# Performance work log

Hardware: AMD Instinct MI355X
Metric: run time of the kernel (lower is better)

Reference implementation:

```python
import jax, jax.numpy as jnp
from jax import lax
import numpy as np

D_MODEL = 1024
BATCH = 4
SEQ = 8192
DEPTH = 2

HEAD_DIM = 64
FOX_HEADS = 8
RET_HEADS = 8
FOX_WIDTH = FOX_HEADS * HEAD_DIM
RET_WIDTH = RET_HEADS * HEAD_DIM
EVEN_MIX_WIDTH = FOX_WIDTH + RET_WIDTH
FOX_Q_BLOCK = 128
RET_CHUNK = 128
EVEN_SIZES = (FOX_WIDTH, FOX_WIDTH, FOX_WIDTH, FOX_HEADS, RET_WIDTH, RET_WIDTH, RET_WIDTH, EVEN_MIX_WIDTH)
EVEN_IN = sum(EVEN_SIZES)
EVEN_SPLITS = tuple(int(v) for v in np.cumsum(EVEN_SIZES)[:-1])
NSA_HEADS = 16
NSA_KV_GROUPS = 4
NSA_HEADS_PER_GROUP = NSA_HEADS // NSA_KV_GROUPS
NSA_WIDTH = NSA_HEADS * HEAD_DIM
NSA_KV_WIDTH = NSA_KV_GROUPS * HEAD_DIM
N_BRANCH = 3
CMP_BLOCK = 32
CMP_STRIDE = 16
CMP_HIDDEN = 256
SLC_BLOCK = 64
SLC_TOPK = 16
WINDOW = 512
NSA_Q_BLOCK = 64
ODD_SIZES = (NSA_WIDTH,) + (NSA_KV_WIDTH,) * 6 + (NSA_HEADS * N_BRANCH, NSA_WIDTH)
ODD_IN = sum(ODD_SIZES)
ODD_SPLITS = tuple(int(v) for v in np.cumsum(ODD_SIZES)[:-1])

RMS_EPS = 1e-6
GN_EPS = 1e-5
NEG = -1e30
FORCE_BONUS = 1e6


def rms_norm(x, g):
    xf = x.astype(jnp.float32)
    y = xf * lax.rsqrt(jnp.mean(xf * xf, axis=-1, keepdims=True) + RMS_EPS)
    return (y * g.astype(jnp.float32)).astype(x.dtype)


def masked_softmax(s, mask):
    s = jnp.where(mask, s, NEG)
    p = jax.nn.softmax(s, axis=-1)
    return jnp.where(mask, p, 0.0)


def alibi_slopes(n):
    return jnp.asarray(2.0 ** (-8.0 * (np.arange(n) + 1) / n), jnp.float32)


def fox_attention(q, k, v, f_logit):
    B, S, H, d = q.shape
    nb = S // FOX_Q_BLOCK
    scale = d ** -0.5
    c = jnp.cumsum(jax.nn.log_sigmoid(f_logit.astype(jnp.float32)), axis=1)
    c_h = c.transpose(0, 2, 1)
    kh = k.transpose(0, 2, 1, 3)
    vh = v.transpose(0, 2, 1, 3)
    qb = q.reshape(B, nb, FOX_Q_BLOCK, H, d).transpose(1, 0, 3, 2, 4)
    cb = c.reshape(B, nb, FOX_Q_BLOCK, H).transpose(1, 0, 3, 2)
    key_pos = jnp.arange(S)

    def block(args):
        qi, ci, bi = args
        t = bi * FOX_Q_BLOCK + jnp.arange(FOX_Q_BLOCK)
        s = jnp.einsum('bhqd,bhkd->bhqk', qi, kh).astype(jnp.float32) * scale
        s = s + ci[..., None] - c_h[:, :, None, :]
        p = masked_softmax(s, key_pos[None, :] <= t[:, None])
        return jnp.einsum('bhqk,bhkd->bhqd', p.astype(vh.dtype), vh)

    o = lax.map(block, (qb, cb, jnp.arange(nb)))
    return o.transpose(1, 0, 3, 2, 4).reshape(B, S, H, d)


def retention_decays(n_heads, chunk):
    lg = np.log(1.0 - 2.0 ** (-5.0 - np.arange(n_heads)))
    i = np.arange(chunk)
    diff = i[:, None] - i[None, :]
    inner = np.where(diff[None] >= 0, np.exp(lg[:, None, None] * np.maximum(diff, 0)[None]), 0.0)
    cross = np.exp(lg[:, None] * (i[None, :] + 1))
    kdec = np.exp(lg[:, None] * (chunk - 1 - i)[None, :])
    cdec = np.exp(lg * chunk)
    return (jnp.asarray(inner, jnp.float32), jnp.asarray(cross, jnp.float32),
            jnp.asarray(kdec, jnp.float32), jnp.asarray(cdec, jnp.float32))


def retention(q, k, v):
    B, S, H, d = q.shape
    n = S // RET_CHUNK
    inner, cross, kdec, cdec = retention_decays(H, RET_CHUNK)

    def chunks(a):
        return a.astype(jnp.float32).reshape(B, n, RET_CHUNK, H, d).transpose(1, 0, 3, 2, 4)

    qc, kc, vc = chunks(q), chunks(k) * (d ** -0.5), chunks(v)

    def step(state, xs):
        qi, ki, vi = xs
        a = jnp.einsum('bhid,bhjd->bhij', qi, ki) * inner
        o = jnp.einsum('bhij,bhje->bhie', a, vi) + jnp.einsum('bhid,bhde->bhie', qi, state) * cross[None, :, :, None]
        state = state * cdec[None, :, None, None] + jnp.einsum('bhjd,bhje->bhde', ki * kdec[None, :, :, None], vi)
        return state, o

    _, o = lax.scan(step, jnp.zeros((B, H, d, d), jnp.float32), (qc, kc, vc))
    o = o.transpose(1, 0, 3, 2, 4).reshape(B, S, H, d)
    mu = jnp.mean(o, axis=-1, keepdims=True)
    var = jnp.mean(jnp.square(o - mu), axis=-1, keepdims=True)
    return ((o - mu) * lax.rsqrt(var + GN_EPS)).reshape(B, S, H * d)


def even_layer(x, norm_g, w_in, b_f, gn_g, w_out):
    B, S, _ = x.shape
    h = rms_norm(x, norm_g)
    u = h @ w_in
    q_f, k_f, v_f, f_l, q_r, k_r, v_r, z = jnp.split(u, EVEN_SPLITS, axis=-1)
    hd = lambda a, n: a.reshape(B, S, n, HEAD_DIM)
    o_f = fox_attention(hd(q_f, FOX_HEADS), hd(k_f, FOX_HEADS), hd(v_f, FOX_HEADS), f_l + b_f)
    o_f = o_f.reshape(B, S, FOX_WIDTH)
    o_r = (retention(hd(q_r, RET_HEADS), hd(k_r, RET_HEADS), hd(v_r, RET_HEADS)) * gn_g).astype(x.dtype)
    y = jnp.concatenate([o_f, o_r], axis=-1) * jax.nn.silu(z)
    return x + y @ w_out


def compress_blocks(a, idx, pe, w1, w2):
    B = a.shape[0]
    nc, l = idx.shape
    ab = a[:, idx] + pe[None, None, :, None, :]
    ab = ab.transpose(0, 1, 3, 2, 4).reshape(B, nc, NSA_KV_GROUPS, l * HEAD_DIM)
    return jax.nn.silu(ab @ w1) @ w2


def nsa_attention(q, kc, vc, ks, vs, kw, vw, gate_logit, pe_k, pe_v, wk1, wk2, wv1, wv2):
    B, S, H, d = q.shape
    G, Hg, QB = NSA_KV_GROUPS, NSA_HEADS_PER_GROUP, NSA_Q_BLOCK
    scale = d ** -0.5
    dtype = q.dtype
    nc = (S - CMP_BLOCK) // CMP_STRIDE + 1
    idx = np.arange(nc)[:, None] * CMP_STRIDE + np.arange(CMP_BLOCK)[None, :]
    cmp_end = jnp.asarray(idx[:, -1], jnp.int32)
    k_cmp = compress_blocks(kc, idx, pe_k, wk1, wk2)
    v_cmp = compress_blocks(vc, idx, pe_v, wv1, wv2)
    ns = S // SLC_BLOCK
    topk = min(SLC_TOPK, ns)
    c0 = np.arange(nc)[:, None] * CMP_STRIDE
    s0 = np.arange(ns)[None, :] * SLC_BLOCK
    overlap = np.clip(np.minimum(c0 + CMP_BLOCK, s0 + SLC_BLOCK) - np.maximum(c0, s0), 0, None)
    cmp_to_slc = jnp.asarray(overlap / CMP_STRIDE, jnp.float32)
    slopes = alibi_slopes(H).reshape(G, Hg)[None, :, :, None, None]
    ks_g = ks.transpose(0, 2, 1, 3)
    vs_g = vs.transpose(0, 2, 1, 3)
    kw_pad = jnp.pad(kw, ((0, 0), (WINDOW, 0), (0, 0), (0, 0)))
    vw_pad = jnp.pad(vw, ((0, 0), (WINDOW, 0), (0, 0), (0, 0)))
    nqb = S // QB
    qb = q.reshape(B, nqb, QB, G, Hg, d).transpose(1, 0, 2, 3, 4, 5)
    gb = gate_logit.reshape(B, nqb, QB, G, Hg, N_BRANCH).transpose(1, 0, 2, 3, 4, 5)
    b_idx = jnp.arange(B)[:, None, None, None]
    g_idx = jnp.arange(G)[None, :, None, None]
    blk = jnp.arange(ns)

    def block(args):
        qi, gi, bi = args
        t = bi * QB + jnp.arange(QB)
        s = jnp.einsum('bqghd,bcgd->bghqc', qi, k_cmp).astype(jnp.float32) * scale
        s = s - slopes * (t[:, None] - cmp_end[None, :]).astype(jnp.float32)
        p_cmp = masked_softmax(s, cmp_end[None, :] <= t[:, None])
        o_cmp = jnp.einsum('bghqc,bcgd->bqghd', p_cmp.astype(dtype), v_cmp)
        imp = p_cmp.sum(axis=2) @ cmp_to_slc
        cur = t // SLC_BLOCK
        valid = blk[None, :] * SLC_BLOCK <= t[:, None]
        forced = (blk[None, :] == 0) | (blk[None, :] == cur[:, None]) | (blk[None, :] == cur[:, None] - 1)
        score = jnp.where(valid, imp + jnp.where(forced, FORCE_BONUS, 0.0), NEG)
        _, sel = lax.top_k(score, topk)
        tok = (sel[..., None] * SLC_BLOCK + jnp.arange(SLC_BLOCK)).reshape(B, G, QB, topk * SLC_BLOCK)
        k_sel = ks_g[b_idx, g_idx, tok]
        v_sel = vs_g[b_idx, g_idx, tok]
        s = jnp.einsum('bqghd,bgqld->bghql', qi, k_sel).astype(jnp.float32) * scale
        s = s - slopes * (t[None, None, :, None] - tok).astype(jnp.float32)[:, :, None]
        p = masked_softmax(s, (tok <= t[None, None, :, None])[:, :, None])
        o_slc = jnp.einsum('bghql,bgqld->bqghd', p.astype(dtype), v_sel)
        start = bi * QB
        k_win = lax.dynamic_slice_in_dim(kw_pad, start, QB + WINDOW, axis=1)
        v_win = lax.dynamic_slice_in_dim(vw_pad, start, QB + WINDOW, axis=1)
        sp = start - WINDOW + jnp.arange(QB + WINDOW)
        wmask = (sp[None, :] <= t[:, None]) & (sp[None, :] > t[:, None] - WINDOW) & (sp[None, :] >= 0)
        s = jnp.einsum('bqghd,bkgd->bghqk', qi, k_win).astype(jnp.float32) * scale
        s = s - slopes * (t[:, None] - sp[None, :]).astype(jnp.float32)
        p = masked_softmax(s, wmask)
        o_win = jnp.einsum('bghqk,bkgd->bqghd', p.astype(dtype), v_win)
        g = jax.nn.sigmoid(gi.astype(jnp.float32)).astype(dtype)
        return g[..., 0:1] * o_cmp + g[..., 1:2] * o_slc + g[..., 2:3] * o_win

    o = lax.map(block, (qb, gb, jnp.arange(nqb)))
    return o.transpose(1, 0, 2, 3, 4, 5).reshape(B, S, H * d)


def odd_layer(x, norm_g, w_in, b_gate, pe_k, pe_v, wk1, wk2, wv1, wv2, w_out):
    B, S, _ = x.shape
    h = rms_norm(x, norm_g)
    u = h @ w_in
    q, kc, vc, ks, vs, kw, vw, gl, z = jnp.split(u, ODD_SPLITS, axis=-1)
    kv = lambda a: a.reshape(B, S, NSA_KV_GROUPS, HEAD_DIM)
    gl = (gl + b_gate).reshape(B, S, NSA_HEADS, N_BRANCH)
    o = nsa_attention(q.reshape(B, S, NSA_HEADS, HEAD_DIM), kv(kc), kv(vc), kv(ks), kv(vs), kv(kw), kv(vw),
                      gl, pe_k, pe_v, wk1, wk2, wv1, wv2)
    return x + (o * jax.nn.silu(z)) @ w_out


def setup_inputs(seed: int = 0) -> dict:
    key = jax.random.key(seed)
    ks = jax.random.split(key, 24)
    ne = (DEPTH + 1) // 2
    no = DEPTH // 2
    nrm = lambda k, shape, sc: jax.random.normal(k, shape, jnp.float32) * sc
    fan_cmp = CMP_BLOCK * HEAD_DIM
    return {
        "x": nrm(ks[0], (BATCH, SEQ, D_MODEL), 1.0),
        "even_norm_g": 1.0 + nrm(ks[1], (ne, D_MODEL), 0.05),
        "even_w_in": nrm(ks[2], (ne, D_MODEL, EVEN_IN), D_MODEL ** -0.5),
        "even_b_f": 1.0 + nrm(ks[3], (ne, FOX_HEADS), 0.1),
        "even_gn_g": 1.0 + nrm(ks[4], (ne, RET_WIDTH), 0.05),
        "even_w_out": nrm(ks[5], (ne, EVEN_MIX_WIDTH, D_MODEL), EVEN_MIX_WIDTH ** -0.5),
        "odd_norm_g": 1.0 + nrm(ks[6], (no, D_MODEL), 0.05),
        "odd_w_in": nrm(ks[7], (no, D_MODEL, ODD_IN), D_MODEL ** -0.5),
        "odd_b_gate": nrm(ks[8], (no, NSA_HEADS * N_BRANCH), 0.1),
        "odd_pe_k": nrm(ks[9], (no, CMP_BLOCK, HEAD_DIM), 0.1),
        "odd_pe_v": nrm(ks[10], (no, CMP_BLOCK, HEAD_DIM), 0.1),
        "odd_wk1": nrm(ks[11], (no, fan_cmp, CMP_HIDDEN), fan_cmp ** -0.5),
        "odd_wk2": nrm(ks[12], (no, CMP_HIDDEN, HEAD_DIM), CMP_HIDDEN ** -0.5),
        "odd_wv1": nrm(ks[13], (no, fan_cmp, CMP_HIDDEN), fan_cmp ** -0.5),
        "odd_wv2": nrm(ks[14], (no, CMP_HIDDEN, HEAD_DIM), CMP_HIDDEN ** -0.5),
        "odd_w_out": nrm(ks[15], (no, NSA_WIDTH, D_MODEL), NSA_WIDTH ** -0.5),
        "final_g": 1.0 + nrm(ks[16], (D_MODEL,), 0.05),
    }


# ... rest of the reference not shown
```

## Files before the change

### kernel.hip

```cpp
#include <hip/hip_runtime.h>
#include <hip/hip_cooperative_groups.h>
#include <stdint.h>
#include <stdio.h>
namespace cg = cooperative_groups;

typedef unsigned short u16;
typedef short bf16x8 __attribute__((ext_vector_type(8)));
typedef short bf16x4 __attribute__((ext_vector_type(4)));
typedef float f32x4 __attribute__((ext_vector_type(4)));

#ifndef ONE_LAUNCH
#define ONE_LAUNCH 1
#endif

#define MTOK 32768
#define SEQ 8192
#define DM 1024
#define LDQ 3072
#define LOG2E 1.4426950408889634f
#define TS 72
#define IMPS 132
#define LDS_BYTES 147520
#define NTHR 512
#define NWAVE 8
// ... 596 lines not shown
    if (lane == 0) red[w] = qs;
    __syncthreads();
    float qmax2 = red[0];
#pragma unroll
    for (int i = 1; i < NWAVE; ++i) qmax2 = fmaxf(qmax2, red[i]);
    const float kmax2 = __uint_as_float(((const uint32_t*)(p.ws + WS_KMAX))[h]);
    const float T2 = 2.f * scale2 * sqrtf(qmax2 * kmax2) * 1.001f + 48.f;
    const float cfirst2 = cfr[qblk * 128] * LOG2E;
    int i_lo = 0;
    for (int base = qblk * 2 - 1; base >= 0; base -= 64) {
      const int ti = base - lane;
      bool skip = false;
      if (ti >= 0) skip = (cfirst2 - cfr[ti * 64 + 63] * LOG2E) < -T2;
      const unsigned long long bal = __ballot(skip);
      if (bal) { i_lo = base - (int)__builtin_ctzll(bal) + 1; break; }
    }
    uint4 rk0, rv0;
    TILE_LD(rk, ksrc + (size_t)i_lo * 64 * LDQ, LDQ); TILE_LD(rv, vsrc + i_lo * 64, MTOK);
    TILE_ST(lds + (i_lo & 1) * (128 * TS), rk); TILE_STV(lds + (i_lo & 1) * (128 * TS) + 64 * TS, rv);
    __syncthreads();
    for (int i = i_lo; i < ntiles; ++i) {
      u16* cur = lds + (i & 1) * (128 * TS);
      const bool more = (i + 1 < ntiles);
      if (more) { TILE_LD(rk, ksrc + (size_t)(i + 1) * 64 * LDQ, LDQ); TILE_LD(rv, vsrc + (i + 1) * 64, MTOK); }
      if (i <= iw) {
        const int s0 = i * 64;
        const bool diag = (i == iw);
        f32x4 s[4];
        qk_tile(cur, q, s, l16, gk);
        float xv[4][4];
        float mx = -1e30f;
#pragma unroll
        for (int kt = 0; kt < 4; ++kt) {
          const float4 c4 = *(const float4*)(cfr + s0 + kt * 16 + gk * 4);
          const float ck[4] = {c4.x, c4.y, c4.z, c4.w};
#pragma unroll
          for (int r = 0; r < 4; ++r) {
            float v = fmaf(s[kt][r], scale2, cq2 - ck[r] * LOG2E);
            if (diag && (s0 + kt * 16 + gk * 4 + r > t)) v = -1e30f;
            xv[kt][r] = v; mx = fmaxf(mx, v);
          }
        }
        mx = fmaxf(mx, __shfl_xor(mx, 16)); mx = fmaxf(mx, __shfl_xor(mx, 32));
        const float mnew = fmaxf(m, mx);
        const float alpha = ex2(m - mnew);
        m = mnew;
        const float muse = fmaxf(mnew, -1e20f);
        float rs = 0.f;
#pragma unroll
        for (int kt = 0; kt < 4; ++kt)
#pragma unroll
          for (int r = 0; r < 4; ++r) { xv[kt][r] = ex2(xv[kt][r] - muse); rs += xv[kt][r]; }
        l = l * alpha + rs;
#pragma unroll
        for (int dt = 0; dt < 4; ++dt) o[dt] *= alpha;
        pv_tile(cur + 64 * TS, xv, o, l16, gk);
      }
      if (more) { u16* nxt = lds + ((i + 1) & 1) * (128 * TS); TILE_ST(nxt, rk); TILE_STV(nxt + 64 * TS, rv); }
      __syncthreads();
    }
    {
      float lt = l; lt += __shfl_xor(lt, 16); lt += __shfl_xor(lt, 32);
      const float inv = lt > 0.f ? 1.f / lt : 0.f;
      const size_t mrow = (size_t)(b * SEQ + t);
#pragma unroll
      for (int dt = 0; dt < 4; ++dt) {
        const int col = h * 64 + dt * 16 + gk * 4;
        const uint2 zz = *(const uint2*)(QK + mrow * LDQ + 2048 + col);
        const float z0 = bf2f(zz.x & 0xffff), z1 = bf2f(zz.x >> 16), z2 = bf2f(zz.y & 0xffff), z3 = bf2f(zz.y >> 16);
        uint2 ov;
        ov.x = pack2(o[dt][0] * inv * silu_f(z0), o[dt][1] * inv * silu_f(z1));
        ov.y = pack2(o[dt][2] * inv * silu_f(z2), o[dt][3] * inv * silu_f(z3));
        *(uint2*)(Y + mrow * DM + col) = ov;
      }
    }
  }
}

__device__ __forceinline__ void fox_knorm(const Params& p) {
  const u16* QK = (const u16*)(p.ws + WS_QK);
  uint32_t* km = (uint32_t*)(p.ws + WS_KMAX);
  const int tid = TIDX, lane = tid & 63, wave = tid >> 6;
  float mx = 0.f;
  for (int row = BIDX * NWAVE + wave; row < MTOK; row += gridDim.x * NWAVE) {
    const uint4 v = *(const uint4*)(QK + (size_t)row * LDQ + 512 + lane * 8);
    const float a0 = bf2f(v.x & 0xffff), a1 = bf2f(v.x >> 16), a2 = bf2f(v.y & 0xffff), a3 = bf2f(v.y >> 16);
    const float a4 = bf2f(v.z & 0xffff), a5 = bf2f(v.z >> 16), a6 = bf2f(v.w & 0xffff), a7 = bf2f(v.w >> 16);
    float ss = a0 * a0 + a1 * a1 + a2 * a2 + a3 * a3 + a4 * a4 + a5 * a5 + a6 * a6 + a7 * a7;
    ss += __shfl_xor(ss, 1); ss += __shfl_xor(ss, 2); ss += __shfl_xor(ss, 4);
    mx = fmaxf(mx, ss);
  }
  if ((lane & 7) == 0) atomicMax(&km[lane >> 3], __float_as_uint(mx));
}

__device__ __forceinline__ void fox_scan(const Params& p, float* ldsf) {
  const float* fl = (const float*)(p.ws + WS_FLOG);
  float* cf = (float*)(p.ws + WS_CFOX);
  double* sd = (double*)ldsf;
  const int tid = TIDX;
  for (int bh = BIDX; bh < 32; bh += gridDim.x) {
    const int b = bh >> 3, h = bh & 7;
    const float bf = p.e_bf[h];
    float ls[16];
    double sum = 0.0;
#pragma unroll
    for (int i = 0; i < 16; ++i) {
      const float xx = fl[(size_t)(b * SEQ + tid * 16 + i) * 8 + h] + bf;
      ls[i] = fminf(xx, 0.f) - log1pf(__expf(-fabsf(xx)));
      sum += (double)ls[i];
    }
    __syncthreads();
    sd[tid] = sum;
    __syncthreads();
    double pre = 0.0;
    for (int j = 0; j < tid; ++j) pre += sd[j];
#pragma unroll
    for (int i = 0; i < 16; ++i) { pre += (double)ls[i]; cf[(size_t)bh * SEQ + tid * 16 + i] = (float)pre; }
  }
}

__device__ __forceinline__ void ret_stepA(const Params& p) {
  const u16* VT = (const u16*)(p.ws + WS_VT);
  float* dS = (float*)(p.ws + WS_DS);
  const int tid_ = TIDX, lane = tid_ & 63, w8 = tid_ >> 6, w = w8 & 3, l16 = lane & 15, gk = lane >> 4;
  for (int u2 = BIDX; u2 < 1024; u2 += gridDim.x) {
    const int u = u2 * 2 + (w8 >> 2);
    const int bh = u >> 6, n = u & 63, b = bh >> 3, h = bh & 7;
    const size_t mcol = (size_t)b * SEQ + n * 128;
    f32x4 acc[4];
#pragma unroll
    for (int dt = 0; dt < 4; ++dt) acc[dt] = (f32x4){0.f, 0.f, 0.f, 0.f};
#pragma unroll
    for (int ks = 0; ks < 4; ++ks) {
      bf16x8 af = *(const bf16x8*)(VT + (size_t)(512 + h * 64 + w * 16 + l16) * MTOK + mcol + ks * 32 + gk * 8);
#pragma unroll
      for (int dt = 0; dt < 4; ++dt) {
        bf16x8 bfr = *(const bf16x8*)(VT + (size_t)(1024 + h * 64 + dt * 16 + l16) * MTOK + mcol + ks * 32 + gk * 8);
        acc[dt] = MFMA(af, bfr, acc[dt]);
      }
    }
#pragma unroll
    for (int dt = 0; dt < 4; ++dt)
#pragma unroll
      for (int r = 0; r < 4; ++r) dS[(size_t)u * 4096 + (w * 16 + gk * 4 + r) * 64 + dt * 16 + l16] = acc[dt][r];
  }
}
__device__ __forceinline__ void ret_stepB(const Params& p) {
  const float* dS = (const float*)(p.ws + WS_DS);
  u16* st = (u16*)(p.ws + WS_ST);
  for (int idx = BIDX * NTHR + TIDX; idx < 32 * 4096; idx += gridDim.x * NTHR) {
    const int bh = idx >> 12, ed = idx & 4095, h = bh & 7;
    const float cdec = __expf(log1pf(-exp2f(-5.f - (float)h)) * 128.f);
    float s = 0.f;
#pragma unroll 8
    for (int n = 0; n < 64; ++n) {
      const size_t a = (size_t)(bh * 64 + n) * 4096 + ed;
      st[a] = f2bf(s);
      s = s * cdec + dS[a];
    }
  }
}
__device__ __forceinline__ void ret_stepC(const Params& p, u16* lds) {
  const u16* QK = (const u16*)(p.ws + WS_QK);
  const u16* VT = (const u16*)(p.ws + WS_VT);
  const u16* st = (const u16*)(p.ws + WS_ST);
  u16* Y = (u16*)(p.ws + WS_Y);
  const int tid = TIDX, lane = tid & 63, w = tid >> 6, l16 = lane & 15, gk = lane >> 4;
  for (int u = BIDX; u < 2048; u += gridDim.x) {
    const int bh = u >> 6, n = u & 63, b = bh >> 3, h = bh & 7;
    const size_t m0 = (size_t)b * SEQ + n * 128;
    const float lg2 = log1pf(-exp2f(-5.f - (float)h)) * LOG2E;
    __syncthreads();
    {
      uint4 r0;
      TILE_LD(r, QK + m0 * LDQ + 1536 + h * 64, LDQ); TILE_ST(lds, r);
      TILE_LD(r, VT + (size_t)(512 + h * 64) * MTOK + m0, MTOK); TILE_STV(lds + 64 * TS, r);
      TILE_LD(r, QK + (m0 + 64) * LDQ + 1536 + h * 64, LDQ); TILE_ST(lds + 128 * TS, r);
      TILE_LD(r, VT + (size_t)(512 + h * 64) * MTOK + m0 + 64, MTOK); TILE_STV(lds + 192 * TS, r);
      TILE_LD(r, st + (size_t)u * 4096, 64); TILE_ST(lds + 256 * TS, r);
    }
    __syncthreads();
    const int iq = 16 * w + l16;
    const size_t mrow = m0 + iq;
    bf16x8 q[2];
#pragma unroll
    for (int ks = 0; ks < 2; ++ks) q[ks] = *(const bf16x8*)(QK + mrow * LDQ + 1024 + h * 64 + ks * 32 + gk * 8);
    f32x4 o[4];
#pragma unroll
    for (int dt = 0; dt < 4; ++dt) o[dt] = (f32x4){0.f, 0.f, 0.f, 0.f};
#pragma unroll
    for (int dt = 0; dt < 4; ++dt)
#pragma unroll
      for (int ks = 0; ks < 2; ++ks) {
        bf16x8 sf = *(const bf16x8*)(lds + 256 * TS + (dt * 16 + l16) * TS + ks * 32 + gk * 8);
        o[dt] = MFMA(sf, q[ks], o[dt]);
      }
    const float cross = ex2(lg2 * (float)(iq + 1));
#pragma unroll
    for (int dt = 0; dt < 4; ++dt) o[dt] *= cross;
#pragma unroll
    for (int k64 = 0; k64 < 2; ++k64) {
      if (k64 * 64 <= 16 * w + 15) {
        f32x4 s[4];
        qk_tile(lds + k64 * 128 * TS, q, s, l16, gk);
        float pp[4][4];
#pragma unroll
        for (int kt = 0; kt < 4; ++kt)
#pragma unroll
          for (int r = 0; r < 4; ++r) {
            const int j = k64 * 64 + kt * 16 + gk * 4 + r;
            pp[kt][r] = (j <= iq) ? s[kt][r] * 0.125f * ex2(lg2 * (float)(iq - j)) : 0.f;
          }
        pv_tile(lds + k64 * 128 * TS + 64 * TS, pp, o, l16, gk);
      }
    }
    float sm = 0.f;
#pragma unroll
    for (int dt = 0; dt < 4; ++dt) sm += o[dt][0] + o[dt][1] + o[dt][2] + o[dt][3];
    sm += __shfl_xor(sm, 16); sm += __shfl_xor(sm, 32);
    const float mu = sm * (1.f / 64.f);
    float vs = 0.f;
#pragma unroll
    for (int dt = 0; dt < 4; ++dt)
#pragma unroll
      for (int r = 0; r < 4; ++r) { const float d = o[dt][r] - mu; vs += d * d; }
    vs += __shfl_xor(vs, 16); vs += __shfl_xor(vs, 32);
    const float rstd = rsqrtf(vs * (1.f / 64.f) + 1e-5f);
#pragma unroll
    for (int dt = 0; dt < 4; ++dt) {
      const int col = h * 64 + dt * 16 + gk * 4;
      const float4 gg = *(const float4*)(p.e_gn + col);
      const uint2 zz = *(const uint2*)(QK + mrow * LDQ + 2048 + 512 + col);
      const float z0 = bf2f(zz.x & 0xffff), z1 = bf2f(zz.x >> 16), z2 = bf2f(zz.y & 0xffff), z3 = bf2f(zz.y >> 16);
      uint2 ov;
      ov.x = pack2((o[dt][0] - mu) * rstd * gg.x * silu_f(z0), (o[dt][1] - mu) * rstd * gg.y * silu_f(z1));
      ov.y = pack2((o[dt][2] - mu) * rstd * gg.z * silu_f(z2), (o[dt][3] - mu) * rstd * gg.w * silu_f(z3));
      *(uint2*)(Y + mrow * DM + 512 + col) = ov;
    }
  }
}

__device__ __forceinline__ void nsa_tile_interior(const u16* sK, const u16* sV, const bf16x8 (&q)[2], f32x4 (&acc)[4],
                                                  float& m, float& l, float slope2, const float (&sk)[16],
                                                  int t, int pos0, bool lanesel, int lane) {
  const int l16 = lane & 15, gk = lane >> 4;
  const float scale2 = 0.125f * LOG2E;
  f32x4 s[4];
  qk_tile(sK, q, s, l16, gk);
  const float c0 = fmaf(-slope2, (float)(t - pos0 - gk * 4), lanesel ? 0.f : -1e30f);
  float xv[4][4];
  float mx = -1e30f;
#pragma unroll
  for (int kt = 0; kt < 4; ++kt)
#pragma unroll
    for (int r = 0; r < 4; ++r) { xv[kt][r] = fmaf(s[kt][r], scale2, sk[kt * 4 + r]); mx = fmaxf(mx, xv[kt][r]); }
  mx += c0;
  mx = fmaxf(mx, __shfl_xor(mx, 16)); mx = fmaxf(mx, __shfl_xor(mx, 32));
  const float mnew = fmaxf(m, mx);
  const float alpha = ex2(m - mnew);
  m = mnew;
  const float off = c0 - fmaxf(mnew, -1e20f);
  float rs = 0.f;
#pragma unroll
  for (int kt = 0; kt < 4; ++kt)
#pragma unroll
    for (int r = 0; r < 4; ++r) { xv[kt][r] = ex2(xv[kt][r] + off); rs += xv[kt][r]; }
  l = l * alpha + rs;
  if (__any(alpha != 1.f)) {
#pragma unroll
    for (int dt = 0; dt < 4; ++dt) acc[dt] *= alpha;
  }
  pv_tile(sV, xv, acc, l16, gk);
}
template <int BR>
__device__ __forceinline__ void nsa_tile(const u16* sK, const u16* sV, const bf16x8 (&q)[2], f32x4 (&acc)[4],
                                         float& m, float& l, float slope2, float gmul,
                                         int t, int pos0, int pstride, int wl, bool lanesel,
                                         float* imp_row, int jbase, float& carry, int lane, float* imp_scale = nullptr) {
  const int l16 = lane & 15, gk = lane >> 4;
  const float scale2 = 0.125f * LOG2E;
  const unsigned wle = lanesel ? (unsigned)wl : 0u;
  f32x4 s[4];
  qk_tile(sK, q, s, l16, gk);
  float xv[4][4];
  float mx = -1e30f;
#pragma unroll
  for (int kt = 0; kt < 4; ++kt)
#pragma unroll
    for (int r = 0; r < 4; ++r) {
      const int dist = t - (pos0 + (kt * 16 + gk * 4 + r) * pstride);
      const float pen = ((unsigned)dist < wle) ? 0.f : -1e30f;
      const float v = fmaf(s[kt][r], scale2, fmaf(-slope2, (float)dist, pen));
      xv[kt][r] = v; mx = fmaxf(mx, v);
    }
  if (BR != 1) {
    mx = fmaxf(mx, __shfl_xor(mx, 16)); mx = fmaxf(mx, __shfl_xor(mx, 32));
    const float mnew = fmaxf(m, mx);
    const float alpha = ex2(m - mnew);
    m = mnew;
    const float muse = fmaxf(mnew, -1e20f);
    float rs = 0.f;
#pragma unroll
    for (int kt = 0; kt < 4; ++kt)
#pragma unroll
      for (int r = 0; r < 4; ++r) { xv[kt][r] = ex2(xv[kt][r] - muse); rs += xv[kt][r]; }
    l = l * alpha + rs;
    if (BR == 2 || BR == 3) {
#pragma unroll
      for (int dt = 0; dt < 4; ++dt) acc[dt] *= alpha;
    }
    if (BR == 3) {
      float p3[4];
#pragma unroll
      for (int kt = 0; kt < 4; ++kt) {
        p3[kt] = xv[kt][3];
        imp_row[jbase + kt * 4 + gk] = 2.f * (xv[kt][0] + xv[kt][1] + xv[kt][2]) + xv[kt][3];
      }
      const int srcl = (lane + 48) & 63;
      const float carry_s = carry * alpha;
#pragma unroll
      for (int kt = 0; kt < 4; ++kt) {
        const float same = __shfl(p3[kt], srcl);
        const float prev = __shfl(kt > 0 ? p3[kt > 0 ? kt - 1 : 0] : carry_s, srcl);
        imp_row[jbase + kt * 4 + gk] += (gk == 0) ? prev : same;
      }
      carry = p3[3];
      if (gk == 0) *imp_scale = mnew;
    }
    if (BR == 2 || BR == 3) pv_tile(sV, xv, acc, l16, gk);
  } else {
    const float muse = fmaxf(m, -1e20f);
    float p3[4];
#pragma unroll
    for (int kt = 0; kt < 4; ++kt) {
      float pn[4];
#pragma unroll
      for (int r = 0; r < 4; ++r) { pn[r] = ex2(xv[kt][r] - muse) * l; xv[kt][r] = pn[r] * gmul; }
      p3[kt] = pn[3];
      xv[kt][0] = xv[kt][0];
      imp_row[jbase + kt * 4 + gk] = 2.f * (pn[0] + pn[1] + pn[2]) + pn[3];
    }
    const int srcl = (lane + 48) & 63;
#pragma unroll
    for (int kt = 0; kt < 4; ++kt) {
      const float same = __shfl(p3[kt], srcl);
      const float prev = __shfl(kt > 0 ? p3[kt > 0 ? kt - 1 : 0] : carry, srcl);
      imp_row[jbase + kt * 4 + gk] += (gk == 0) ? prev : same;
    }
    carry = p3[3];
    pv_tile(sV, xv, acc, l16, gk);
  }
}

__device__ __forceinline__ void nsa_phase(const Params& p, u16* lds) {
  const u16* U = (const u16*)(p.ws + WS_QK);
  const u16* VT = (const u16*)(p.ws + WS_VT);
  const u16* KC = (const u16*)(p.ws + WS_KCMP);
  const u16* VC = (const u16*)(p.ws + WS_VCMPT);
  const float* GL = (const float*)(p.ws + WS_GL);
  u16* Y = (u16*)(p.ws + WS_Y);
  float* imp = (float*)(lds + 512 * TS);
  uint32_t* umask = (uint32_t*)(imp + 128 * IMPS);
  int* ulist = (int*)(umask + 4);
  const int tid = TIDX, lane = tid & 63, w = tid >> 6, l16 = lane & 15, gk = lane >> 4;
  const int qt = w & 1, hd = w >> 1;
  uint2* totl = (uint2*)imp + 128 + (size_t)w * 256 + lane;
  const int BIG = 1 << 30;
  int* uslot = ulist + 128;
  unsigned* uctr = (unsigned*)(p.ws + WS_KMAX) + 24;
  for (;;) {
    __syncthreads();
    if (tid == 0) uslot[0] = (int)atomicAdd(uctr, 1u);
    __syncthreads();
    const int unit = uslot[0];
    if (unit >= 4096) break;
    const int bg = unit & 15, qh = 255 - (unit >> 4), b = bg >> 2, g = bg & 3;
    const int t0 = qh * 32, qb = t0 >> 6, t = t0 + 16 * qt + l16;
    const size_t mrow = (size_t)b * SEQ + t;
    const int h = g * 4 + hd;
    bf16x8 q[2];
#pragma unroll
    for (int ks = 0; ks < 2; ++ks) q[ks] = *(const bf16x8*)(U + mrow * LDQ + h * 64 + ks * 32 + gk * 8);
    const float slope2 = exp2f(-0.5f * (float)(h + 1)) * LOG2E;
    const float g1 = sigmoid_f(GL[mrow * 48 + h * 3] + p.o_bg[h * 3]);
    float sk[16];
#pragma unroll
    for (int i = 0; i < 16; ++i) sk[i] = slope2 * (float)((i >> 2) * 16 + (i & 3));
    float qn2 = 0.f;
#pragma unroll
    for (int ks = 0; ks < 2; ++ks)
#pragma unroll
      for (int e = 0; e < 8; ++e) { const float v = bf2f((u16)q[ks][e]); qn2 += v * v; }
    qn2 += __shfl_xor(qn2, 16); qn2 += __shfl_xor(qn2, 32);
#pragma unroll
    for (int o2 = 1; o2 <= 8; o2 <<= 1) qn2 = fmaxf(qn2, __shfl_xor(qn2, o2));
    const uint32_t* kmx = (const uint32_t*)(p.ws + WS_KMAX);
    const float sc2 = 0.125f * LOG2E;
    const float T_slc = 2.02f * sc2 * sqrtf(qn2 * __uint_as_float(kmx[8 + g])) + 48.f;
    const float T_win = 2.02f * sc2 * sqrtf(qn2 * __uint_as_float(kmx[12 + g])) + 48.f;
    const float T_cmp = 2.05f * sc2 * sqrtf(qn2 * __uint_as_float(kmx[16 + g])) + 16.f * slope2 + 48.f;
    const int tq0w = t0 + 16 * qt;
    f32x4 acc[4];
    float m = -1e30f, l = 0.f;
#pragma unroll
    for (int dt = 0; dt < 4; ++dt) acc[dt] = (f32x4){0.f, 0.f, 0.f, 0.f};
    __syncthreads();
    for (int i = tid; i < 128 * IMPS; i += NTHR) imp[i] = 0.f;
    if (tid < 4) umask[tid] = 0u;
    float* imp_row = imp + (hd * 32 + 16 * qt + l16) * IMPS;
    float carry = 0.f;
    uint4 rk0, rk1, rk2, rk3, rv0, rv1, rv2, rv3;
    u16* impbase_unused = nullptr; (void)impbase_unused;
#define SLOT(k) (lds + (k) * (128 * TS))
#define LD1(k, kp, ks_, vp, vs_) { rk##k = *(const uint4*)((kp) + (long)(tid >> 3) * (ks_) + (tid & 7) * 8); rv##k = *(const uint4*)((vp) + (long)(tid >> 3) * (vs_) + (tid & 7) * 8); }
#define ST1(k) { *(uint4*)(SLOT(k) + (tid >> 3) * TS + (tid & 7) * 8) = rk##k; TILE_STV_(SLOT(k) + 64 * TS, rv##k) }
    const int ntc = ((t0 >> 4) >> 6) + 1;
    const u16* kcs = KC + (size_t)bg * 512 * 64;
    const u16* vcs = VC + (size_t)bg * 32768;
#define CMP_LD(k, i) if ((i) < ntc) LD1(k, kcs + (size_t)(i) * 64 * 64, 64, vcs + (i) * 64, 512)
    float* mrec = (float*)(uslot + 4) + (w * 16 + l16) * 8;
    {
      const int ngrp = (ntc + 3) >> 2;
      CMP_LD(0, 0) CMP_LD(1, 1) CMP_LD(2, 2) CMP_LD(3, 3)
#pragma unroll 1
      for (int gi = 0; gi < ngrp; ++gi) {
        const int ib = gi * 4;
        __syncthreads();
        if (ib < ntc) ST1(0) if (ib + 1 < ntc) ST1(1) if (ib + 2 < ntc) ST1(2) if (ib + 3 < ntc) ST1(3)
        __syncthreads();
        if (gi + 1 < ngrp) { CMP_LD(0, ib + 4) CMP_LD(1, ib + 5) CMP_LD(2, ib + 6) CMP_LD(3, ib + 7) }
#pragma unroll 1
        for (int k = 0; k < 4; ++k) {
          const int i = ib + k;
          if (i < ntc) {
            const int dmin = tq0w - (16 * (64 * i + 63) + 31);
            if (dmin > 0 && slope2 * (float)dmin > T_cmp) { carry = 0.f; if (gk == 0) mrec[i] = -1e30f; continue; }
            nsa_tile<3>(SLOT(k), SLOT(k) + 64 * TS, q, acc, m, l, slope2, g1, t, 16 * (64 * i) + 31, 16, BIG, true, imp_row, 16 * i, carry, lane, mrec + i);
          }
        }
      }
      float lt = l; lt += __shfl_xor(lt, 16); lt += __shfl_xor(lt, 32);
      const float inv = lt > 0.f ? 1.f / lt : 0.f;
      const float mfin = fmaxf(m, -1e20f);
#pragma unroll 1
      for (int i = 0; i < ntc; ++i) {
        const float f = ex2(fmaxf(mrec[i], -1e20f) - mfin) * inv;
#pragma unroll
        for (int kt = 0; kt < 4; ++kt) imp_row[16 * i + kt * 4 + gk] *= f;
      }
      const float og = g1 * inv;
#pragma unroll
      for (int dt = 0; dt < 4; ++dt) acc[dt] *= og;
    }
    __syncthreads();
    {
      const int qi = w * 4 + gk;
      const int c8 = l16 * 8;
      uint32_t selb = 0u;
      if (qb < 16) {
#pragma unroll
        for (int i = 0; i < 8; ++i) if (c8 + i <= qb) selb |= (1u << i);
      } else {
        float val[8];
        const float* ra = imp + qi * IMPS + c8;
#pragma unroll
        for (int i4 = 0; i4 < 2; ++i4) {
          const float4 v0 = *(const float4*)(ra + 4 * i4);
          const float4 v1 = *(const float4*)(ra + 32 * IMPS + 4 * i4);
          const float4 v2 = *(const float4*)(ra + 64 * IMPS + 4 * i4);
          const float4 v3 = *(const float4*)(ra + 96 * IMPS + 4 * i4);
          val[4 * i4] = ((v0.x + v1.x) + v2.x) + v3.x; val[4 * i4 + 1] = ((v0.y + v1.y) + v2.y) + v3.y;
          val[4 * i4 + 2] = ((v0.z + v1.z) + v2.z) + v3.z; val[4 * i4 + 3] = ((v0.w + v1.w) + v2.w) + v3.w;
        }
#pragma unroll
        for (int i = 0; i < 8; ++i) {
          const int j = c8 + i;
          const bool forced = (j == 0) || (j == qb) || (j == qb - 1);
          if (forced) selb |= (1u << i);
          if (forced || j > qb) val[i] = -1.f;
        }
#pragma unroll 1
        for (int it = 0; it < 13; ++it) {
          float best = -2.f; int bj = 0;
#pragma unroll
          for (int i = 0; i < 8; ++i) {
            const float v = ((selb >> i) & 1u) ? -1.f : val[i];
            if (v > best) { best = v; bj = c8 + i; }
          }
#pragma unroll
          for (int o = 1; o <= 8; o <<= 1) {
            const float ov = __shfl_xor(best, o); const int oj = __shfl_xor(bj, o);
            if (ov > best || (ov == best && oj < bj)) { best = ov; bj = oj; }
          }
          if ((bj >> 3) == l16) selb |= (1u << (bj & 7));
        }
      }
      uint32_t wd = selb << ((l16 & 3) * 8);
      wd |= __shfl_xor(wd, 1); wd |= __shfl_xor(wd, 2);
      __syncthreads();
      uint32_t* selw = (uint32_t*)imp;
      if ((l16 & 3) == 0) selw[qi * 4 + (l16 >> 2)] = wd;
      uint32_t uq = wd; uq |= __shfl_xor(uq, 16); uq |= __shfl_xor(uq, 32);
      if (gk == 0 && (l16 & 3) == 0) atomicOr(&umask[l16 >> 2], uq);
    }
    __syncthreads();
    const uint32_t* selq = (const uint32_t*)imp + (16 * qt + l16) * 4;
    const uint32_t sel0 = selq[0], sel1 = selq[1], sel2 = selq[2], sel3 = selq[3];
    uint32_t wun0 = sel0, wun1 = sel1, wun2 = sel2, wun3 = sel3;
#pragma unroll
    for (int o = 1; o <= 8; o <<= 1) { wun0 |= __shfl_xor(wun0, o); wun1 |= __shfl_xor(wun1, o); wun2 |= __shfl_xor(wun2, o); wun3 |= __shfl_xor(wun3, o); }
    int nsl = 0;
    {
      const uint32_t u0 = umask[0], u1 = umask[1], u2 = umask[2], u3 = umask[3];
      nsl = __popc(u0) + __popc(u1) + __popc(u2) + __popc(u3);
      if (tid < 128) {
        const uint32_t uw = tid < 32 ? u0 : tid < 64 ? u1 : tid < 96 ? u2 : u3;
        if ((uw >> (tid & 31)) & 1u) {
          int pos = __popc(uw & ((1u << (tid & 31)) - 1u));
          if (tid >= 32) pos += __popc(u0);
          if (tid >= 64) pos += __popc(u1);
          if (tid >= 96) pos += __popc(u2);
          ulist[pos] = tid;
        }
      }
    }
    __syncthreads();
#pragma unroll
    for (int dt = 0; dt < 4; ++dt) {
      uint2 o2; o2.x = pack2(acc[dt][0], acc[dt][1]); o2.y = pack2(acc[dt][2], acc[dt][3]);
      totl[dt * 64] = o2;
    }
#pragma unroll 1
    for (int br = 1; br < 3; ++br) {
      m = -1e30f; l = 0.f;
#pragma unroll
      for (int dt = 0; dt < 4; ++dt) acc[dt] = (f32x4){0.f, 0.f, 0.f, 0.f};
      int wfirst = ((t0 - 511) >> 6) << 6; if (wfirst < 0) wfirst = 0;
      const int nt = (br == 1) ? nsl : ((qb * 64 - wfirst) >> 6) + 1;
      const int ngrp = (nt + 3) >> 2;
      const u16* kb = U + (size_t)b * SEQ * LDQ + (br == 1 ? 1536 : 1792) + g * 64;
      const u16* vb = VT + (size_t)((br == 1 ? 0 : 256) + g * 64) * MTOK + (size_t)b * SEQ;
#define SRC_S0(i) ((br == 1) ? ulist[nt - 1 - (i)] * 64 : wfirst + 64 * (nt - 1 - (i)))
#define BR_LD(k, i) if ((i) < nt) { const int s_ = SRC_S0(i); LD1(k, kb + (size_t)s_ * LDQ, LDQ, vb + s_, MTOK) }
      BR_LD(0, 0) BR_LD(1, 1) BR_LD(2, 2) BR_LD(3, 3)
#pragma unroll 1
      for (int gi = 0; gi < ngrp; ++gi) {
        const int ib = gi * 4;
        __syncthreads();
        if (ib < nt) ST1(0) if (ib + 1 < nt) ST1(1) if (ib + 2 < nt) ST1(2) if (ib + 3 < nt) ST1(3)
        __syncthreads();
        if (gi + 1 < ngrp) { BR_LD(0, ib + 4) BR_LD(1, ib + 5) BR_LD(2, ib + 6) BR_LD(3, ib + 7) }
#pragma unroll 1
        for (int k = 0; k < 4; ++k) {
          const int i = ib + k;
          if (i < nt) {
            const int s0 = SRC_S0(i);
            bool wsel = true, ls = true;
            int wl = 512;
            if (br == 1) {
              const int j = s0 >> 6, jw = j >> 5, jb = j & 31;
              const uint32_t ww = jw == 0 ? wun0 : jw == 1 ? wun1 : jw == 2 ? wun2 : wun3;
              const uint32_t sw = jw == 0 ? sel0 : jw == 1 ? sel1 : jw == 2 ? sel2 : sel3;
              wsel = (ww >> jb) & 1u; ls = (sw >> jb) & 1u; wl = BIG;
            }
            if (wsel) {
              const int dminw = tq0w - (s0 + 63);
              if (dminw > 0 && slope2 * (float)dminw > (br == 1 ? T_slc : T_win)) wsel = false;
            }
            if (wsel) {
              const int tq0 = t0 + 16 * qt;
              const bool interior = (s0 + 63 <= tq0) && (br == 1 || s0 + 512 > tq0 + 15);
              if (interior) nsa_tile_interior(SLOT(k), SLOT(k) + 64 * TS, q, acc, m, l, slope2, sk, t, s0, ls, lane);
              else nsa_tile<2>(SLOT(k), SLOT(k) + 64 * TS, q, acc, m, l, slope2, g1, t, s0, 1, wl, ls, imp_row, 0, carry, lane);
            }
          }
        }
      }
      {
        float lt = l; lt += __shfl_xor(lt, 16); lt += __shfl_xor(lt, 32);
        const float gt = sigmoid_f(GL[mrow * 48 + h * 3 + br] + p.o_bg[h * 3 + br]);
        const float sc = lt > 0.f ? gt / lt : 0.f;
#pragma unroll
        for (int dt = 0; dt < 4; ++dt) {
          const uint2 pv = totl[dt * 64];
          const float r0 = bf2f(pv.x & 0xffff) + acc[dt][0] * sc, r1 = bf2f(pv.x >> 16) + acc[dt][1] * sc;
          const float r2 = bf2f(pv.y & 0xffff) + acc[dt][2] * sc, r3 = bf2f(pv.y >> 16) + acc[dt][3] * sc;
          if (br == 1) {
            uint2 o2; o2.x = pack2(r0, r1); o2.y = pack2(r2, r3);
            totl[dt * 64] = o2;
          } else {
            const int col = h * 64 + dt * 16 + gk * 4;
            const uint2 zz = *(const uint2*)(U + mrow * LDQ + 2048 + col);
            const float z0 = bf2f(zz.x & 0xffff), z1 = bf2f(zz.x >> 16), z2 = bf2f(zz.y & 0xffff), z3 = bf2f(zz.y >> 16);
            uint2 ov;
            ov.x = pack2(r0 * silu_f(z0), r1 * silu_f(z1));
            ov.y = pack2(r2 * silu_f(z2), r3 * silu_f(z3));
            *(uint2*)(Y + mrow * DM + col) = ov;
          }
        }
      }
    }
#undef SLOT
#undef LD1
#undef ST1
#undef CMP_LD
#undef SRC_S0
#undef BR_LD
  }
}

__device__ __forceinline__ void final_norm(const Params& p) {
  const int lane = TIDX & 63, wave = TIDX >> 6;
  for (int row = BIDX * NWAVE + wave; row < MTOK; row += gridDim.x * NWAVE) {
    float4* xr = (float4*)(p.out + (size_t)row * DM);
    float4 v[4];
    float ss = 0.f;
#pragma unroll
    for (int i = 0; i < 4; ++i) {
      v[i] = xr[lane + 64 * i];
      ss += v[i].x * v[i].x + v[i].y * v[i].y + v[i].z * v[i].z + v[i].w * v[i].w;
    }
#pragma unroll
    for (int o = 32; o >= 1; o >>= 1) ss += __shfl_xor(ss, o);
    const float rstd = rsqrtf(ss * (1.f / DM) + 1e-6f);
#pragma unroll
    for (int i = 0; i < 4; ++i) {
      const float4 gg = ((const float4*)p.fin_g)[lane + 64 * i];
      xr[lane + 64 * i] = (float4){v[i].x * rstd * gg.x, v[i].y * rstd * gg.y, v[i].z * rstd * gg.z, v[i].w * rstd * gg.w};
    }
  }
}

#define XB_XCNT(j)  (64 * (j))
#define XB_XSUB(j)  (1024 + 64 * (j))
#define XB_XGEN(j)  (2048 + 64 * (j))
#define XB_TOP      3072
#define XB_TOPGEN   3136
#define XB_WORDS    3200
#define LAS __attribute__((address_space(3)))
__device__ __forceinline__ unsigned xb_ld(unsigned* q) { return __hip_atomic_load(q, __ATOMIC_RELAXED, __HIP_MEMORY_SCOPE_AGENT); }
__device__ __forceinline__ unsigned xb_add(unsigned* q, unsigned v) { return __hip_atomic_fetch_add(q, v, __ATOMIC_RELAXED, __HIP_MEMORY_SCOPE_AGENT); }
__device__ __forceinline__ unsigned xb_xcc_id() { return (unsigned)__builtin_amdgcn_s_getreg((3 << 11) | 20) & 0xFu; }
__device__ __forceinline__ void grid_bar(const Params& p, unsigned xcc, volatile unsigned* st) {
  asm volatile("s_waitcnt vmcnt(0)" ::: "memory");
  __syncthreads();
  if (TIDX == 0) {
    unsigned* bar = (unsigned*)(p.ws + WS_BAR);
    __builtin_amdgcn_s_waitcnt(0);
    unsigned nloc = st[0], nx = st[1];
    if (nloc == 0u) {
      const unsigned G = gridDim.x;
      for (;;) {
        unsigned sum = 0u, cnt = 0u, mine = 0u, below = 0u;
#pragma unroll
        for (unsigned j = 0; j < 16; ++j) { const unsigned c = xb_ld(&bar[XB_XCNT(j)]); sum += c; cnt += (c > 0u) ? 1u : 0u; mine = (j == xcc) ? c : mine; below += (j < xcc && c > 0u) ? 1u : 0u; }
        nloc = mine; nx = cnt; st[3] = below;
        if (sum == G) break;
        __builtin_amdgcn_s_sleep(1);
      }
      st[0] = nloc; st[1] = nx;
    }
    const unsigned old = xb_add(&bar[XB_XSUB(xcc)], 1u);
    const unsigned gen = old / nloc;
    if (old + 1u == (gen + 1u) * nloc) {
      __builtin_amdgcn_fence(__ATOMIC_RELEASE, "agent");
      asm volatile("s_waitcnt vmcnt(0)" ::: "memory");
      const unsigned og = xb_add(&bar[XB_TOP], 1u);
      const unsigned tg = og / nx;
      if (og + 1u == (tg + 1u) * nx) xb_add(&bar[XB_TOPGEN], 1u);
      else while (xb_ld(&bar[XB_TOPGEN]) == tg) __builtin_amdgcn_s_sleep(1);
      __builtin_amdgcn_fence(__ATOMIC_ACQUIRE, "agent");
      xb_add(&bar[XB_XGEN(xcc)], 1u);
      asm volatile("s_waitcnt vmcnt(0)" ::: "memory");
    } else {
      while (xb_ld(&bar[XB_XGEN(xcc)]) == gen) __builtin_amdgcn_s_sleep(1);
      __builtin_amdgcn_fence(__ATOMIC_ACQUIRE, "agent");
      asm volatile("s_waitcnt vmcnt(0)" ::: "memory");
    }
  }
  __syncthreads();
}

__device__ __forceinline__ void nsa_knorm(const Params& p) {
  if (BIDX < 64) return;
  const u16* U = (const u16*)(p.ws + WS_QK);
  uint32_t* km = (uint32_t*)(p.ws + WS_KMAX);
  const int tid = TIDX, lane = tid & 63, wave = tid >> 6;
  float mx = 0.f;
  for (int row = (BIDX - 64) * NWAVE + wave; row < MTOK; row += (gridDim.x - 64) * NWAVE) {
    const uint4 v = *(const uint4*)(U + (size_t)row * LDQ + 1536 + lane * 8);
    const float a0 = bf2f(v.x & 0xffff), a1 = bf2f(v.x >> 16), a2 = bf2f(v.y & 0xffff), a3 = bf2f(v.y >> 16);
    const float a4 = bf2f(v.z & 0xffff), a5 = bf2f(v.z >> 16), a6 = bf2f(v.w & 0xffff), a7 = bf2f(v.w >> 16);
    float ss = a0 * a0 + a1 * a1 + a2 * a2 + a3 * a3 + a4 * a4 + a5 * a5 + a6 * a6 + a7 * a7;
    ss += __shfl_xor(ss, 1); ss += __shfl_xor(ss, 2); ss += __shfl_xor(ss, 4);
    mx = fmaxf(mx, ss);
  }
  if ((lane & 7) == 0) atomicMax(&km[8 + (lane >> 3)], __float_as_uint(mx));
}

__global__ void __launch_bounds__(NTHR, 2) mega(Params p_in) {
  Params p = p_in;
  p.pad = __builtin_amdgcn_readfirstlane((int)threadIdx.x >> 6);
  extern __shared__ __attribute__((aligned(16))) unsigned char lds_raw[];
  u16* lds = (u16*)lds_raw;
  const unsigned xcc = xb_xcc_id();
  volatile unsigned* bst = (volatile unsigned*)(lds_raw + 147456);
  if (threadIdx.x < 4) bst[threadIdx.x] = 0u;
  __syncthreads();
  if (p_in.coop && threadIdx.x == 0) bst[2] = xb_add((unsigned*)(p_in.ws + WS_BAR) + XB_XCNT(xcc), 1u);
  __syncthreads();
  cg::grid_group grid = cg::this_grid();
  if (p_in.coop == 2) grid.sync();
#define PH_ON(k) (p.ph_lo <= (k) && (k) <= p.ph_hi)
#define PH_SYNC(k) if (p.coop && p.ph_lo <= (k) && (k) < p.ph_hi) grid_bar(p, xcc, bst);
  if (PH_ON(0)) {
    rms_rows_fl(p, (float*)lds);
    conv_t(p, (u16*)(p.ws + WS_WT0), p.e_win, 1024, 4104, 4352, 0);
    conv_t(p, (u16*)(p.ws + WS_WT1), p.o_win, 1024, 3632, 3840, 1);
    conv_t(p, (u16*)(p.ws + WS_WO0), p.e_wout, 1024, 1024, 1024, 2);
    conv_t(p, (u16*)(p.ws + WS_WO1), p.o_wout, 1024, 1024, 1024, 2);
    conv_t(p, (u16*)(p.ws + WS_W1K), p.o_wk1, 2048, 256, 256, 2);
    conv_t(p, (u16*)(p.ws + WS_W1V), p.o_wv1, 2048, 256, 256, 2);
    conv_t(p, (u16*)(p.ws + WS_W2K), p.o_wk2, 256, 64, 256, 2);
    conv_t(p, (u16*)(p.ws + WS_W2V), p.o_wv2, 256, 64, 256, 2);
    pe_partial(p);
    if (BIDX == 0 && TIDX < 32) ((uint32_t*)(p.ws + WS_KMAX))[TIDX] = 0u;
    for (int i = BIDX * NTHR + TIDX; i < MTOK; i += gridDim.x * NTHR) ((float*)(p.ws + WS_SSQ))[i] = 0.f;
  }
  PH_SYNC(0)
  if (PH_ON(1)) gemm_inproj(p, 0, lds, 0);
  PH_SYNC(1)
  if (PH_ON(2)) {
    fox_scan(p, (float*)lds); ret_stepA(p); fox_knorm(p);
    if (BIDX == gridDim.x - 1) {
      for (int i = TIDX; i < 512; i += NTHR) {
        const float* part = (const float*)(p.ws + WS_PEP);
        float sum = 0.f;
        for (int kc = 0; kc < 16; ++kc) sum += part[((i >> 8) * 16 + kc) * 256 + (i & 255)];
        ((float*)(p.ws + WS_PEB))[i] = sum;
      }
    }
  }
  PH_SYNC(2)
  if (PH_ON(3)) { ret_stepB(p); fox_phase(p, lds); }
  PH_SYNC(3)
  if (PH_ON(4)) ret_stepC(p, lds);
  PH_SYNC(4)
  if (PH_ON(5)) gemm_outproj(p, 0, lds);
  PH_SYNC(5)
  if (PH_ON(7)) gemm_inproj(p, 1, lds, 0);
  PH_SYNC(7)
  if (PH_ON(8)) { gemm_cmp1(p, lds); gemm_inproj(p, 1, lds, 1); nsa_knorm(p); }
  PH_SYNC(8)
  if (PH_ON(10)) nsa_phase(p, lds);
  PH_SYNC(10)
  if (PH_ON(11)) gemm_outproj(p, 1, lds);
  PH_SYNC(11)
  if (PH_ON(12)) final_norm(p);
}

extern "C" void kernel_launch(void* const* d_in, const int* in_sizes, int n_in, void* d_out, int out_size, void* d_ws,
                              size_t ws_size, hipStream_t stream) {
  static int grid_blocks = 0;
  if (!grid_blocks) {
    int dev = 0, cus = 0, per_cu = 0;
    hipGetDevice(&dev);
    hipDeviceGetAttribute(&cus, hipDeviceAttributeMultiprocessorCount, dev);
    hipFuncSetAttribute((const void*)mega, hipFuncAttributeMaxDynamicSharedMemorySize, LDS_BYTES);
    hipOccupancyMaxActiveBlocksPerMultiprocessor(&per_cu, (const void*)mega, NTHR, LDS_BYTES);
    if (per_cu < 1) per_cu = 1;
    if (per_cu > 1) per_cu = 1;
    grid_blocks = cus * per_cu;
    (void)hipGetLastError();
  }
  Params p{};
  p.x = (const float*)d_in[0]; p.e_ng = (const float*)d_in[1]; p.e_win = (const float*)d_in[2];
  p.e_bf = (const float*)d_in[3]; p.e_gn = (const float*)d_in[4]; p.e_wout = (const float*)d_in[5];
  p.o_ng = (const float*)d_in[6]; p.o_win = (const float*)d_in[7]; p.o_bg = (const float*)d_in[8];
  p.o_pek = (const float*)d_in[9]; p.o_pev = (const float*)d_in[10]; p.o_wk1 = (const float*)d_in[11];
  p.o_wk2 = (const float*)d_in[12]; p.o_wv1 = (const float*)d_in[13]; p.o_wv2 = (const float*)d_in[14];
  p.o_wout = (const float*)d_in[15]; p.fin_g = (const float*)d_in[16];
// ... 15 lines not shown
```

Baseline: 2.225 ms.

## Use precomputed softmax max bound in NSA branches, batch scan loads, two-row final norm

For the selected and window branches of NSA, the running softmax max is fixed up front to a bound derived from the query norm and the per-group maximum key norm. This skips the per-tile max reduction, the rescale and the accumulator scaling whenever the bound is small. The retention state scan now loads 16 chunk deltas at once before running the serial recurrence, which exposes memory-level parallelism. The final RMSNorm processes two rows per wave per iteration. The fixed max risks overflow or underflow if the bound is loose, and the two-row loop assumes the row count divides evenly.

```diff
diff --git a/kernel.hip b/kernel.hip
--- a/kernel.hip
+++ b/kernel.hip
@@ -772,11 +772,16 @@
     const int bh = idx >> 12, ed = idx & 4095, h = bh & 7;
     const float cdec = __expf(log1pf(-exp2f(-5.f - (float)h)) * 128.f);
     float s = 0.f;
-#pragma unroll 8
-    for (int n = 0; n < 64; ++n) {
-      const size_t a = (size_t)(bh * 64 + n) * 4096 + ed;
-      st[a] = f2bf(s);
-      s = s * cdec + dS[a];
+#pragma unroll 1
+    for (int n0 = 0; n0 < 64; n0 += 16) {
+      float d[16];
+#pragma unroll
+      for (int k = 0; k < 16; ++k) d[k] = dS[(size_t)(bh * 64 + n0 + k) * 4096 + ed];
+#pragma unroll
+      for (int k = 0; k < 16; ++k) {
+        st[(size_t)(bh * 64 + n0 + k) * 4096 + ed] = f2bf(s);
+        s = s * cdec + d[k];
+      }
     }
   }
 }
@@ -862,7 +867,7 @@
 
 __device__ __forceinline__ void nsa_tile_interior(const u16* sK, const u16* sV, const bf16x8 (&q)[2], f32x4 (&acc)[4],
                                                   float& m, float& l, float slope2, const float (&sk)[16],
-                                                  int t, int pos0, bool lanesel, int lane) {
+                                                  int t, int pos0, bool lanesel, int lane, bool fixm) {
   const int l16 = lane & 15, gk = lane >> 4;
   const float scale2 = 0.125f * LOG2E;
   f32x4 s[4];
@@ -874,6 +879,17 @@
   for (int kt = 0; kt < 4; ++kt)
 #pragma unroll
     for (int r = 0; r < 4; ++r) { xv[kt][r] = fmaf(s[kt][r], scale2, sk[kt * 4 + r]); mx = fmaxf(mx, xv[kt][r]); }
+  if (fixm) {
+    const float offf = c0 - m;
+    float rsf = 0.f;
+#pragma unroll
+    for (int kt = 0; kt < 4; ++kt)
+#pragma unroll
+      for (int r = 0; r < 4; ++r) { xv[kt][r] = ex2(xv[kt][r] + offf); rsf += xv[kt][r]; }
+    l += rsf;
+    pv_tile(sV, xv, acc, l16, gk);
+    return;
+  }
   mx += c0;
   mx = fmaxf(mx, __shfl_xor(mx, 16)); mx = fmaxf(mx, __shfl_xor(mx, 32));
   const float mnew = fmaxf(m, mx);
@@ -896,7 +912,7 @@
 __device__ __forceinline__ void nsa_tile(const u16* sK, const u16* sV, const bf16x8 (&q)[2], f32x4 (&acc)[4],
                                          float& m, float& l, float slope2, float gmul,
                                          int t, int pos0, int pstride, int wl, bool lanesel,
-                                         float* imp_row, int jbase, float& carry, int lane, float* imp_scale = nullptr) {
+                                         float* imp_row, int jbase, float& carry, int lane, float* imp_scale = nullptr, bool fixm = false) {
   const int l16 = lane & 15, gk = lane >> 4;
   const float scale2 = 0.125f * LOG2E;
   const unsigned wle = lanesel ? (unsigned)wl : 0u;
@@ -913,6 +929,16 @@
       const float v = fmaf(s[kt][r], scale2, fmaf(-slope2, (float)dist, pen));
       xv[kt][r] = v; mx = fmaxf(mx, v);
     }
+  if (BR == 2 && fixm) {
+    float rsf = 0.f;
+#pragma unroll
+    for (int kt = 0; kt < 4; ++kt)
+#pragma unroll
+      for (int r = 0; r < 4; ++r) { xv[kt][r] = ex2(xv[kt][r] - m); rsf += xv[kt][r]; }
+    l += rsf;
+    pv_tile(sV, xv, acc, l16, gk);
+    return;
+  }
   if (BR != 1) {
     mx = fmaxf(mx, __shfl_xor(mx, 16)); mx = fmaxf(mx, __shfl_xor(mx, 32));
     const float mnew = fmaxf(m, mx);
@@ -1020,6 +1046,7 @@
     const float T_win = 2.02f * sc2 * sqrtf(qn2 * __uint_as_float(kmx[12 + g])) + 48.f;
     const float T_cmp = 2.05f * sc2 * sqrtf(qn2 * __uint_as_float(kmx[16 + g])) + 16.f * slope2 + 48.f;
     const int tq0w = t0 + 16 * qt;
+    const float mfix_slc = 1.01f * sc2 * sqrtf(qn2 * __uint_as_float(kmx[8 + g])), mfix_win = 1.01f * sc2 * sqrtf(qn2 * __uint_as_float(kmx[12 + g]));
     f32x4 acc[4];
     float m = -1e30f, l = 0.f;
 #pragma unroll
@@ -1152,7 +1179,9 @@
     }
 #pragma unroll 1
     for (int br = 1; br < 3; ++br) {
-      m = -1e30f; l = 0.f;
+      const float mfix = (br == 1) ? mfix_slc : mfix_win;
+      const bool fixm = mfix < 50.f;
+      m = fixm ? mfix : -1e30f; l = 0.f;
 #pragma unroll
       for (int dt = 0; dt < 4; ++dt) acc[dt] = (f32x4){0.f, 0.f, 0.f, 0.f};
       int wfirst = ((t0 - 511) >> 6) << 6; if (wfirst < 0) wfirst = 0;
@@ -1190,8 +1219,8 @@
             if (wsel) {
               const int tq0 = t0 + 16 * qt;
               const bool interior = (s0 + 63 <= tq0) && (br == 1 || s0 + 512 > tq0 + 15);
-              if (interior) nsa_tile_interior(SLOT(k), SLOT(k) + 64 * TS, q, acc, m, l, slope2, sk, t, s0, ls, lane);
-              else nsa_tile<2>(SLOT(k), SLOT(k) + 64 * TS, q, acc, m, l, slope2, g1, t, s0, 1, wl, ls, imp_row, 0, carry, lane);
+              if (interior) nsa_tile_interior(SLOT(k), SLOT(k) + 64 * TS, q, acc, m, l, slope2, sk, t, s0, ls, lane, fixm);
+              else nsa_tile<2>(SLOT(k), SLOT(k) + 64 * TS, q, acc, m, l, slope2, g1, t, s0, 1, wl, ls, imp_row, 0, carry, lane, nullptr, fixm);
             }
           }
         }
@@ -1231,22 +1260,27 @@
 
 __device__ __forceinline__ void final_norm(const Params& p) {
   const int lane = TIDX & 63, wave = TIDX >> 6;
-  for (int row = BIDX * NWAVE + wave; row < MTOK; row += gridDim.x * NWAVE) {
-    float4* xr = (float4*)(p.out + (size_t)row * DM);
-    float4 v[4];
-    float ss = 0.f;
+  const int nrw = gridDim.x * NWAVE;
+  for (int row = BIDX * NWAVE + wave; row < MTOK; row += 2 * nrw) {
+    float4* xr0 = (float4*)(p.out + (size_t)row * DM);
+    float4* xr1 = (float4*)(p.out + (size_t)(row + nrw) * DM);
+    float4 v0[4], v1[4];
+    float s0 = 0.f, s1 = 0.f;
+#pragma unroll
+    for (int i = 0; i < 4; ++i) { v0[i] = xr0[lane + 64 * i]; v1[i] = xr1[lane + 64 * i]; }
 #pragma unroll
     for (int i = 0; i < 4; ++i) {
-      v[i] = xr[lane + 64 * i];
-      ss += v[i].x * v[i].x + v[i].y * v[i].y + v[i].z * v[i].z + v[i].w * v[i].w;
-    }
-#pragma unroll
-    for (int o = 32; o >= 1; o >>= 1) ss += __shfl_xor(ss, o);
-    const float rstd = rsqrtf(ss * (1.f / DM) + 1e-6f);
+      s0 += v0[i].x * v0[i].x + v0[i].y * v0[i].y + v0[i].z * v0[i].z + v0[i].w * v0[i].w;
+      s1 += v1[i].x * v1[i].x + v1[i].y * v1[i].y + v1[i].z * v1[i].z + v1[i].w * v1[i].w;
+    }
+#pragma unroll
+    for (int o = 32; o >= 1; o >>= 1) { s0 += __shfl_xor(s0, o); s1 += __shfl_xor(s1, o); }
+    const float r0 = rsqrtf(s0 * (1.f / DM) + 1e-6f), r1 = rsqrtf(s1 * (1.f / DM) + 1e-6f);
 #pragma unroll
     for (int i = 0; i < 4; ++i) {
       const float4 gg = ((const float4*)p.fin_g)[lane + 64 * i];
-      xr[lane + 64 * i] = (float4){v[i].x * rstd * gg.x, v[i].y * rstd * gg.y, v[i].z * rstd * gg.z, v[i].w * rstd * gg.w};
+      xr0[lane + 64 * i] = (float4){v0[i].x * r0 * gg.x, v0[i].y * r0 * gg.y, v0[i].z * r0 * gg.z, v0[i].w * r0 * gg.w};
+      xr1[lane + 64 * i] = (float4){v1[i].x * r1 * gg.x, v1[i].y * r1 * gg.y, v1[i].z * r1 * gg.z, v1[i].w * r1 * gg.w};
     }
   }
 }
```

After: 2.193 ms. About the same (-1.4%).
